# Performance work log

Hardware: AMD Instinct MI355X
Metric: run time of the kernel (lower is better)

## Reference

```python
"""One inference step (1 trunk layer) of a hybrid causal decoder with parallel head groups.

Layer (sandwich RMSNorm + adaLN conditioning on every sub-layer):
  mod = silu(c) @ w_ada + b_ada -> (shift1, scale1, gate1, shift2, scale2, gate2)
  h   = RMSNorm_pre_mix(x) * (1 + scale1) + shift1
  [v_pool | x_conv | B | C] = h @ w_in                         (single combined input projection)
  mixer A (multi-scale pooling, 4 channel groups, trailing windows 2/4/8/16):
      y_A = pool_scale * groupwise_linear(mean_window(v_pool) - v_pool)
  mixer B (short gated conv, 8 heads x 64 channels): y_B = B * dwconv3_causal(C * x_conv)
  x   = x + gate1 * RMSNorm_post_mix([y_A | y_B] @ w_out)     (single output projection)
  h2  = RMSNorm_pre_ffn(x) * (1 + scale2) + shift2
  u   = dwconv3_causal(h2 @ ffn_w_up);  [a | b] = u
  x   = x + gate2 * RMSNorm_post_ffn((silu(a) * b) @ ffn_w_down)

Inputs:
  x_prompt (BATCH, SEQ, D_MODEL), x_sample (DEC_BATCH, DEC_SEQ, D_MODEL)
  state_pool (DEPTH, DEC_BATCH, POOL_BUF, D_POOL)   last 15 pooling-mixer input rows
  state_conv (DEPTH, DEC_BATCH, CONV_W-1, D_CONV)   last 2 rows of C*x_conv
  state_ffn  (DEPTH, DEC_BATCH, CONV_W-1, 2*D_FF)   last 2 up-projected FFN rows
  c_prompt (BATCH, D_MODEL), c_sample (DEC_BATCH, D_MODEL), then per-layer weights (leading DEPTH axis).
Outputs (tuple):
  y_prompt (BATCH, SEQ, D_MODEL), y_sample (DEC_BATCH, DEC_SEQ, D_MODEL),
  new_pool_prompt (DEPTH, BATCH, POOL_BUF, D_POOL), new_conv_prompt (DEPTH, BATCH, CONV_W-1, D_CONV),
  new_ffn_prompt (DEPTH, BATCH, CONV_W-1, 2*D_FF),
  new_pool_sample (DEPTH, DEC_BATCH, POOL_BUF, D_POOL), new_conv_sample (DEPTH, DEC_BATCH, CONV_W-1, D_CONV),
  new_ffn_sample (DEPTH, DEC_BATCH, CONV_W-1, 2*D_FF)
"""
import jax, jax.numpy as jnp
from jax import lax

D_MODEL = 1024
BATCH = 8
SEQ = 2048
DEPTH = 1
DEC_BATCH = 128
DEC_SEQ = 4
PAST_LEN = 16384

D_MIX = D_MODEL
D_POOL = D_MIX // 2
D_CONV = D_MIX - D_POOL
POOL_WINDOWS = (2, 4, 8, 16)
N_POOL_GROUPS = len(POOL_WINDOWS)
POOL_GC = D_POOL // N_POOL_GROUPS
POOL_BUF = max(POOL_WINDOWS) - 1
CONV_W = 3
D_FF = 2816
D_IN_PROJ = D_POOL + 3 * D_CONV
RMS_EPS = 1e-6


def rmsnorm(x, g):
    xf = x.astype(jnp.float32)
    r = xf * lax.rsqrt(jnp.mean(xf * xf, axis=-1, keepdims=True) + RMS_EPS)
    return (r * g.astype(jnp.float32)).astype(x.dtype)


def causal_dwconv(p, w):
    T = p.shape[1] - (CONV_W - 1)
    out = p[:, 0:T] * w[0]
    for k in range(1, CONV_W):
        out = out + p[:, k:k + T] * w[k]
    return out


def pool_mixer(p, pos0, pool_w, pool_scale):
    T = p.shape[1] - POOL_BUF
    pf = p.astype(jnp.float32)
    cs = jnp.concatenate([jnp.zeros_like(pf[:, :1]), jnp.cumsum(pf, axis=1)], axis=1)
    cur = pf[:, POOL_BUF:]
    t = jnp.arange(T, dtype=jnp.int32)
    outs = []
    for g, w in enumerate(POOL_WINDOWS):
        sl = slice(g * POOL_GC, (g + 1) * POOL_GC)
        s = cs[:, POOL_BUF + 1:POOL_BUF + 1 + T, sl] - cs[:, POOL_BUF + 1 - w:POOL_BUF + 1 - w + T, sl]
        cnt = jnp.minimum(w, pos0 + t + 1).astype(jnp.float32)[None, :, None]
        outs.append(s / cnt - cur[..., sl])
    d = jnp.stack(outs, axis=2).astype(p.dtype)
    y = jnp.einsum('btgc,gcd->btgd', d, pool_w)
    return y.reshape(y.shape[0], T, D_POOL) * pool_scale


def trunk_layer(x, c, pool_buf, conv_buf, ffn_buf, pos0, w_ada, b_ada, g_pre_mix, g_post_mix,
                g_pre_ffn, g_post_ffn, w_in, pool_w, pool_scale, conv_w, w_out,
                ffn_w_up, ffn_conv_w, ffn_w_down):
    mod = (jax.nn.silu(c) @ w_ada + b_ada)[:, None, :]
    sh1, sc1, gt1, sh2, sc2, gt2 = jnp.split(mod, 6, axis=-1)
    h = rmsnorm(x, g_pre_mix) * (1 + sc1) + sh1
    proj = h @ w_in
    v_pool, x_conv, gate_b, gate_c = jnp.split(
        proj, [D_POOL, D_POOL + D_CONV, D_POOL + 2 * D_CONV], axis=-1)
    pool_in = jnp.concatenate([pool_buf, v_pool], axis=1)
    y_pool = pool_mixer(pool_in, pos0, pool_w, pool_scale)
    conv_in = jnp.concatenate([conv_buf, gate_c * x_conv], axis=1)
    y_conv = gate_b * causal_dwconv(conv_in, conv_w)
    mix = jnp.concatenate([y_pool, y_conv], axis=-1) @ w_out
    x = x + gt1 * rmsnorm(mix, g_post_mix)
    h2 = rmsnorm(x, g_pre_ffn) * (1 + sc2) + sh2
    up = h2 @ ffn_w_up
    ffn_in = jnp.concatenate([ffn_buf, up], axis=1)
    a, b = jnp.split(causal_dwconv(ffn_in, ffn_conv_w), 2, axis=-1)
    f = (jax.nn.silu(a) * b) @ ffn_w_down
    x = x + gt2 * rmsnorm(f, g_post_ffn)
    return x, pool_in[:, -POOL_BUF:], conv_in[:, -(CONV_W - 1):], ffn_in[:, -(CONV_W - 1):]


def setup_inputs(seed: int = 0) -> dict:
    key = jax.random.key(seed)
    ks = jax.random.split(key, 24)
    f32 = jnp.float32
    nrm = lambda k, s, sc: jax.random.normal(k, s, f32) * sc
    return {
        'x_prompt': nrm(ks[0], (BATCH, SEQ, D_MODEL), 1.0),
        'x_sample': nrm(ks[1], (DEC_BATCH, DEC_SEQ, D_MODEL), 1.0),
        'state_pool': nrm(ks[2], (DEPTH, DEC_BATCH, POOL_BUF, D_POOL), 1.0),
        'state_conv': nrm(ks[3], (DEPTH, DEC_BATCH, CONV_W - 1, D_CONV), 1.0),
        'state_ffn': nrm(ks[4], (DEPTH, DEC_BATCH, CONV_W - 1, 2 * D_FF), 1.0),
        'c_prompt': nrm(ks[5], (BATCH, D_MODEL), 1.0),
        'c_sample': nrm(ks[6], (DEC_BATCH, D_MODEL), 1.0),
        'w_ada': nrm(ks[7], (DEPTH, D_MODEL, 6 * D_MODEL), 0.02),
        'b_ada': nrm(ks[8], (DEPTH, 6 * D_MODEL), 0.02),
        'g_pre_mix': 1.0 + nrm(ks[9], (DEPTH, D_MODEL), 0.05),
        'g_post_mix': 1.0 + nrm(ks[10], (DEPTH, D_MODEL), 0.05),
        'g_pre_ffn': 1.0 + nrm(ks[11], (DEPTH, D_MODEL), 0.05),
        'g_post_ffn': 1.0 + nrm(ks[12], (DEPTH, D_MODEL), 0.05),
        'w_in': nrm(ks[13], (DEPTH, D_MODEL, D_IN_PROJ), D_MODEL ** -0.5),
        'pool_w': nrm(ks[14], (DEPTH, N_POOL_GROUPS, POOL_GC, POOL_GC), POOL_GC ** -0.5),
        'pool_scale': 1.0 + nrm(ks[15], (DEPTH, D_POOL), 0.1),
        'conv_w': nrm(ks[16], (DEPTH, CONV_W, D_CONV), CONV_W ** -0.5),
        'w_out': nrm(ks[17], (DEPTH, D_MIX, D_MODEL), D_MIX ** -0.5),
        'ffn_w_up': nrm(ks[18], (DEPTH, D_MODEL, 2 * D_FF), D_MODEL ** -0.5),
        'ffn_conv_w': nrm(ks[19], (DEPTH, CONV_W, 2 * D_FF), CONV_W ** -0.5),
        'ffn_w_down': nrm(ks[20], (DEPTH, D_FF, D_MODEL), D_FF ** -0.5),
    }


def reference(x_prompt, x_sample, state_pool, state_conv, state_ffn, c_prompt, c_sample,
              w_ada, b_ada, g_pre_mix, g_post_mix, g_pre_ffn, g_post_ffn, w_in, pool_w,
              pool_scale, conv_w, w_out, ffn_w_up, ffn_conv_w, ffn_w_down):
    xp, xs = x_prompt, x_sample
    npp, ncp, nfp, nps, ncs, nfs = [], [], [], [], [], []
    for l in range(DEPTH):
        wl = (w_ada[l], b_ada[l], g_pre_mix[l], g_post_mix[l], g_pre_ffn[l], g_post_ffn[l],
              w_in[l], pool_w[l], pool_scale[l], conv_w[l], w_out[l],
              ffn_w_up[l], ffn_conv_w[l], ffn_w_down[l])
        zp = jnp.zeros((xp.shape[0], POOL_BUF, D_POOL), xp.dtype)
        zc = jnp.zeros((xp.shape[0], CONV_W - 1, D_CONV), xp.dtype)
        zf = jnp.zeros((xp.shape[0], CONV_W - 1, 2 * D_FF), xp.dtype)
        xp, sp, sc, sf = trunk_layer(xp, c_prompt, zp, zc, zf, 0, *wl)
        npp.append(sp); ncp.append(sc); nfp.append(sf)
        xs, sp2, sc2, sf2 = trunk_layer(xs, c_sample, state_pool[l], state_conv[l], state_ffn[l],
                                        PAST_LEN, *wl)
        nps.append(sp2); ncs.append(sc2); nfs.append(sf2)
    return (xp, xs, jnp.stack(npp), jnp.stack(ncp), jnp.stack(nfp),
            jnp.stack(nps), jnp.stack(ncs), jnp.stack(nfs))
```

## Files before the change

kernel.hip:

```cpp
#include <hip/hip_runtime.h>
#include <hip/hip_cooperative_groups.h>
#include <cstdio>
#include <cstdint>
namespace cg = cooperative_groups;
namespace pg8 {
#define PG8_LAS __attribute__((address_space(3)))
typedef unsigned short bf16_t;
typedef short bf16x8 __attribute__((ext_vector_type(8)));
typedef float f32x4 __attribute__((ext_vector_type(4)));
typedef unsigned u32x4 __attribute__((ext_vector_type(4)));
constexpr int BM = 256, BK = 64, HALF = 128, HTB = HALF * BK * 2  , STAGE_BYTES = 8 * HTB, NXCD = 8, WGM = 8;

__host__ __device__ __forceinline__ int lds_byte(int r, int c) { const int st = (r >> 4) * 2 + (c >> 5), rr = r & 15, cc = c & 31, ob = rr * 64 + cc * 2; return st * 1024 + (ob ^ (((ob >> 9) & 1) << 5)); }
__host__ __device__ __forceinline__ void stage_rc(int b, int& R, int& C) { const int st = b / 1024, sb = b % 1024, swz = sb ^ (((sb >> 9) & 1) << 5); R = (st >> 1) * 16 + swz / 64; C = (st & 1) * 32 + (swz % 64) / 2; }
__host__ __device__ __forceinline__ int perm32(int rho) { const int n = rho >> 4, i = rho & 15; return 8 * (i >> 2) + 4 * n + (i & 3); }

struct Unit { int pm, pn, ks; };
struct Gemm { const bf16_t* A; const bf16_t* Bt; int M, N, K; int P = 0; };

struct StaticOrder {
    int nM, nN, nwg, G, c;
    __host__ __device__ void init(int M, int N, int G_, int c_) { nM = M / BM; nN = N / BM; nwg = nM * nN; G = G_; c = c_; }
    __host__ __device__ bool next(int i, Unit& u) const {
        const long L = (long)i * G + c; if (L >= nwg) return false;
// ... 4 lines not shown
    __device__ __forceinline__ void a_ready(const Unit&) const {}
    __device__ __forceinline__ void done(const Unit&) const {}
};

__device__ __forceinline__ unsigned cvt_pk_bf16(float lo, float hi) { unsigned r; asm volatile("v_cvt_pk_bf16_f32 %0, %1, %2" : "=v"(r) : "v"(lo), "v"(hi)); return r; }
typedef float f32x2 __attribute__((ext_vector_type(2)));
__device__ __forceinline__ f32x2 gelu_pk(f32x2 v) {
    const f32x2 av = __builtin_elementwise_abs(v), d = av * 0.2316418882f + 1.0f;
    f32x2 t; t.x = __builtin_amdgcn_rcpf(d.x); t.y = __builtin_amdgcn_rcpf(d.y);
    f32x2 q = t * 0.5307027145f + (-0.7265760135f); q = q * t + 0.7107068705f; q = q * t + (-0.142248368f); q = q * t + 0.127414796f; q = q * t;
    const f32x2 s = (v * v) * (-0.72134752044f);
    f32x2 e; e.x = __builtin_amdgcn_exp2f(s.x); e.y = __builtin_amdgcn_exp2f(s.y);
    const f32x2 m = v * (q * e), r = v - m;
    f32x2 o; o.x = v.x < 0.f ? m.x : r.x; o.y = v.y < 0.f ? m.y : r.y; return o;
}

template <int ACT  > struct EpiBf16 {
    static constexpr bool PERM = true, AFTER_DRAIN = false; static_assert(ACT == 0 || ACT == 1, "EpiBf16: ACT is 0 (none) or 1 (gelu_pk)");
    bf16_t* O; int ldc; const float* bias; int split_cols; size_t split_stride; float scale0;
    __device__ __forceinline__ void operator()(const f32x4 (&acc)[2][2][4][2], const Unit& u, int wr, int wc, int fr, int fq) const {
        const int row0 = u.pm * BM + wr * 64 + fr; int colt = u.pn * BM; bf16_t* base = O;
        float sc = 1.f; if (split_cols) { const int t = colt / split_cols; base += (size_t)t * split_stride; colt -= t * split_cols; if (t == 0) sc = scale0; }
        const int col0 = colt + wc * 32 + 8 * fq, bcol0 = u.pn * BM + wc * 32 + 8 * fq;
        f32x4 bv[2][2];
#pragma unroll
        for (int bj = 0; bj < 2; ++bj)
#pragma unroll
            for (int n = 0; n < 2; ++n) bv[bj][n] = bias ? *(const f32x4*)(bias + bcol0 + bj * HALF + 4 * n) : (f32x4){0.f, 0.f, 0.f, 0.f};
#pragma unroll
        for (int ai = 0; ai < 2; ++ai)
#pragma unroll
            for (int m = 0; m < 4; ++m) { bf16_t* rowp = base + (size_t)(row0 + ai * HALF + m * 16) * ldc + col0;
#pragma unroll
                for (int bj = 0; bj < 2; ++bj) { f32x4 v0 = acc[ai][bj][m][0] + bv[bj][0], v1 = acc[ai][bj][m][1] + bv[bj][1];
                    if (ACT == 1) { f32x2 a = gelu_pk((f32x2){v0[0], v0[1]}), b = gelu_pk((f32x2){v0[2], v0[3]}), c = gelu_pk((f32x2){v1[0], v1[1]}), d = gelu_pk((f32x2){v1[2], v1[3]});
                        v0 = (f32x4){a.x, a.y, b.x, b.y}; v1 = (f32x4){c.x, c.y, d.x, d.y}; }
                    v0 = v0 * sc; v1 = v1 * sc; u32x4 w; w.x = cvt_pk_bf16(v0[0], v0[1]); w.y = cvt_pk_bf16(v0[2], v0[3]); w.z = cvt_pk_bf16(v1[0], v1[1]); w.w = cvt_pk_bf16(v1[2], v1[3]);
                    *(u32x4*)(rowp + bj * HALF) = w; } }
    }
};
struct EpiF32 {
    static constexpr bool PERM = false, AFTER_DRAIN = false;
    float* O; int ldc;
    __device__ __forceinline__ void operator()(const f32x4 (&acc)[2][2][4][2], const Unit& u, int wr, int wc, int fr, int fq) const {
        const int row0 = u.pm * BM + wr * 64 + fr, col0 = u.pn * BM + wc * 32 + 4 * fq;
#pragma unroll
        for (int ai = 0; ai < 2; ++ai)
#pragma unroll
            for (int m = 0; m < 4; ++m) { float* rowp = O + (size_t)(row0 + ai * HALF + m * 16) * ldc + col0;
#pragma unroll
                for (int bj = 0; bj < 2; ++bj)
#pragma unroll
                    for (int n = 0; n < 2; ++n) *(f32x4*)(rowp + bj * HALF + n * 16) = acc[ai][bj][m][n]; }
    }
};
__device__ __forceinline__ f32x4 shfl4(f32x4 v, int src) { f32x4 r; r.x = __shfl(v.x, src); r.y = __shfl(v.y, src); r.z = __shfl(v.z, src); r.w = __shfl(v.w, src); return r; }
template <int N> __device__ __forceinline__ float dpp_ror(float v) { return __builtin_bit_cast(float, __builtin_amdgcn_mov_dpp(__builtin_bit_cast(int, v), 0x120 + N, 0xf, 0xf, true)); }
template <int N> __device__ __forceinline__ f32x4 ror4(f32x4 v) { f32x4 r; r.x = dpp_ror<N>(v.x); r.y = dpp_ror<N>(v.y); r.z = dpp_ror<N>(v.z); r.w = dpp_ror<N>(v.w); return r; }
template <int N> __device__ __forceinline__ float dpp_shr_old(float old, float v) { return __builtin_bit_cast(float, __builtin_amdgcn_update_dpp(__builtin_bit_cast(int, old), __builtin_bit_cast(int, v), 0x110 + N, 0xf, 0xf, false)); }
template <int N> __device__ __forceinline__ f32x4 shr4(f32x4 old, f32x4 v) { f32x4 r; r.x = dpp_shr_old<N>(old.x, v.x); r.y = dpp_shr_old<N>(old.y, v.y); r.z = dpp_shr_old<N>(old.z, v.z); r.w = dpp_shr_old<N>(old.w, v.w); return r; }
struct EpiUpGate {
    static constexpr bool PERM = true, AFTER_DRAIN = false;
    bf16_t* G; const float* cw; const float* st; float* nfp; float* nfs; float* edge; PG8_LAS float* eb;
    __device__ __forceinline__ void operator()(const f32x4 (&acc)[2][2][4][2], const Unit& u, int wr, int wc, int fr, int fq) const {
        const int lane = fq * 16 + fr;
        const int tc0 = wc * 32 + 8 * fq, j0 = u.pn * 128 + tc0;
        const int src1 = (lane & 48) | ((fr + 15) & 15), src2 = (lane & 48) | ((fr + 14) & 15);
        const bool sample = u.pm >= 64;
        PG8_LAS float* wl = eb + 2048;
        { const int t_ = (int)threadIdx.x; if (t_ < 256) { const int c_ = (t_ < 128 ? 0 : 2816 - 128) + u.pn * 128 + t_;
#pragma unroll
            for (int k = 0; k < 3; ++k) wl[k * 256 + t_] = cw[k * 5632 + c_]; } }
        if (!sample && fr >= 14) {
#pragma unroll
            for (int ai = 0; ai < 2; ++ai)
#pragma unroll
                for (int bj = 0; bj < 2; ++bj)
#pragma unroll
                    for (int n = 0; n < 2; ++n) *(PG8_LAS f32x4*)(eb + ((2 * ai + wr) * 2 + (fr - 14)) * 256 + 128 * bj + tc0 + 4 * n) = acc[ai][bj][3][n];
        }
        asm volatile("s_waitcnt lgkmcnt(0)" ::: "memory"); __builtin_amdgcn_s_barrier(); asm volatile("" ::: "memory");
#pragma unroll
        for (int ai = 0; ai < 2; ++ai) {
            const int blk = 2 * ai + wr;
#pragma unroll
            for (int m = 0; m < 4; ++m) {
                const int r = 128 * ai + 64 * wr + 16 * m + fr;
                int wo = tc0; asm volatile("" : "+v"(wo));
                f32x4 uu[2][2];
#pragma unroll
                for (int bj = 0; bj < 2; ++bj)
#pragma unroll
                    for (int n = 0; n < 2; ++n) {
                        const f32x4 x = acc[ai][bj][m][n];
                        f32x4 p1, p2;
                        if (!sample) {
                            if (m > 0) {
                                const f32x4 xp = acc[ai][bj][m > 0 ? m - 1 : 0][n];
                                p1 = shr4<1>(ror4<1>(xp), x); p2 = shr4<2>(ror4<2>(xp), x);
                            } else {
                                f32x4 b1 = (f32x4){0.f, 0.f, 0.f, 0.f}, b2 = b1;
                                if (blk > 0) { b1 = *(const PG8_LAS f32x4*)(eb + ((blk - 1) * 2 + 1) * 256 + 128 * bj + tc0 + 4 * n);
                                               b2 = *(const PG8_LAS f32x4*)(eb + ((blk - 1) * 2 + (fr == 0 ? 0 : 1)) * 256 + 128 * bj + tc0 + 4 * n); }
                                p1 = shr4<1>(b1, x); p2 = shr4<2>(b2, x);
                            }
                        } else {
// ... 285 lines not shown
            PG8_WAIT_L(8); PG8_BAR; PG8_WAIT_L(0); PG8_MMA(0, 0, At, B0); PG8_BAR; PG8_SCHED;
            PG8_LDB(B1, 1, 1); PG8_STAGE(PG8_SB(1, 0), b3, voffB);
            PG8_BAR; PG8_WAIT_L(0); PG8_MMA(0, 1, At, B1); PG8_BAR;
            PG8_LDA(At, 1, 1); PG8_STAGE(PG8_SA(1, 0), a3, voffA);
            PG8_BAR; PG8_WAIT_L(0); PG8_MMA(1, 0, At, B0); PG8_BAR; PG8_SCHED;
            PG8_STAGE(PG8_SB(1, 1), b3 + hstep, voffB);
            PG8_WAIT_V(6); PG8_BAR; PG8_MMA(1, 1, At, B1); PG8_BAR;
            }
        }
        if constexpr (ALIGN_EPI) { if (wr == 0) PG8_BAR; }
        if constexpr (!Epi::AFTER_DRAIN) { E(acc, cur, wr, wc, fr, fq); S.done(cur); }
        if (!has_next) break;
#pragma unroll
        for (int a = 0; a < 2; ++a)
#pragma unroll
            for (int b = 0; b < 2; ++b)
#pragma unroll
                for (int m = 0; m < 4; ++m)
#pragma unroll
                    for (int n = 0; n < 2; ++n) acc[a][b][m][n] = (f32x4){0.f, 0.f, 0.f, 0.f};
        cur = nxt; cA = nA; cB = nB; ++ui;
        if constexpr (ALIGN_EPI) { if (wr == 1) PG8_BAR; }
    }
    PG8_WAIT_V(0);
    if constexpr (!ALIGN_EPI) { if (wr == 0) PG8_BAR; }
    PG8_BAR;
    if constexpr (Epi::AFTER_DRAIN) { E.fused(acc, cur, wr, wc, fr, fq, lds, wid, lane); S.done(cur); }
#undef PG8_SA
#undef PG8_SB
#undef PG8_STAGE
#undef PG8_LDA
#undef PG8_LDB
#undef PG8_MMA
#undef PG8_WAIT_V
#undef PG8_WAIT_L
#undef PG8_BAR
#undef PG8_SCHED
}
}
#define LAS __attribute__((address_space(3)))
typedef unsigned short bf16;
typedef unsigned v4u __attribute__((ext_vector_type(4)));
typedef unsigned v2u __attribute__((ext_vector_type(2)));
typedef float f32x4 __attribute__((ext_vector_type(4)));
typedef float f32x2v __attribute__((ext_vector_type(2)));
typedef short bf16x8 __attribute__((ext_vector_type(8)));
#ifndef REPMASK
#define REPMASK 0
#endif
#ifndef MK_COOP
#define MK_COOP 1
#endif
constexpr int NWAVES = 8, NPHASE = 10;
constexpr int MP = 16384, MS = 512, M = MP + MS, D = 1024, DIN = 2048, DFF = 2816, DUP = 5632, NBATCH = 136, NMOD = 6144;
constexpr float EPS = 1e-6f;
constexpr size_t MiB = 1u << 20;
constexpr size_t WS_CTL = 0, CTL_ZERO_BYTES = 1 * MiB, WS_MOD = 1 * MiB, WS_WIN = 5 * MiB, WS_WOUT = 9 * MiB, WS_WUP = 11 * MiB, WS_WDN = 22 * MiB, WS_EDGE = 28 * MiB,
                 WS_H = 34 * MiB, WS_DY = 67 * MiB, WS_PROJ = 100 * MiB, WS_MIX = 100 * MiB, WS_G = 67 * MiB, WS_F = 160 * MiB, WS_XB = 228 * MiB, WS_PART = 200 * MiB  , WS_X1 = 168 * MiB  , WS_END = 256 * MiB;
constexpr int CNT_BANK_WORDS = 64 * 64;
constexpr size_t O_Y = 0, O_NPP = 17301504, O_NCP = 17362944, O_NFP = 17371136, O_NPS = 17461248, O_NCS = 18444288, O_NFS = 18575360, O_END = 20017152;
constexpr int RING_BYTES = 131072, EB_OFF = 131072, LDS_BYTES = 147456;
#define LDS_WAIT() asm volatile("s_waitcnt lgkmcnt(0)" ::: "memory")

__device__ __forceinline__ unsigned f2bf(float f) { unsigned u = __builtin_bit_cast(unsigned, f); return (u + 0x7fffu + ((u >> 16) & 1u)) >> 16; }
__device__ __forceinline__ unsigned pk2(float lo, float hi) { unsigned r; asm("v_cvt_pk_bf16_f32 %0, %1, %2" : "=v"(r) : "v"(lo), "v"(hi)); return r; }
__device__ __forceinline__ void unpack8(v4u v, float (&f)[8]) {
    f[0] = __builtin_bit_cast(float, v.x << 16); f[1] = __builtin_bit_cast(float, v.x & 0xffff0000u);
    f[2] = __builtin_bit_cast(float, v.y << 16); f[3] = __builtin_bit_cast(float, v.y & 0xffff0000u);
    f[4] = __builtin_bit_cast(float, v.z << 16); f[5] = __builtin_bit_cast(float, v.z & 0xffff0000u);
    f[6] = __builtin_bit_cast(float, v.w << 16); f[7] = __builtin_bit_cast(float, v.w & 0xffff0000u);
}
__device__ __forceinline__ v4u pack8(const float (&f)[8]) { v4u o; o.x = pk2(f[0], f[1]); o.y = pk2(f[2], f[3]); o.z = pk2(f[4], f[5]); o.w = pk2(f[6], f[7]); return o; }
__device__ __forceinline__ float wave_sum(float v) {
#pragma unroll
    for (int o = 1; o < 64; o <<= 1) v += __shfl_xor(v, o);
    return v;
}
__device__ __forceinline__ float silu_f(float a) { return a * __builtin_amdgcn_rcpf(1.0f + __expf(-a)); }

struct Args { const float* in[21]; float* out; unsigned char* ws; int ph_lo, ph_hi; };
enum { I_XP = 0, I_XS, I_SPOOL, I_SCONV, I_SFFN, I_CP, I_CS, I_WADA, I_BADA, I_GPREMIX, I_GPOSTMIX, I_GPREFFN, I_GPOSTFFN, I_WIN, I_POOLW, I_POOLS, I_CONVW, I_WOUT, I_WUP, I_FCONVW, I_WDN };

__device__ __forceinline__ const float* xrow(const Args& a, int m) { return m < MP ? a.in[I_XP] + (size_t)m * D : a.in[I_XS] + (size_t)(m - MP) * D; }
__device__ __forceinline__ int batch_of(int m) { return m < MP ? (m >> 11) : 8 + ((m - MP) >> 2); }

__device__ __forceinline__ void tr_item(const float* W, int ldw, int k0, int n0, bf16* WT, int ldt, int drow0, int dk0, LAS float* scr, int lane) {
    float tv[64];
#pragma unroll
    for (int i = 0; i < 64; ++i) tv[i] = W[(size_t)(k0 + i) * ldw + n0 + lane];
    __builtin_amdgcn_sched_barrier(0);
#pragma unroll
    for (int i = 0; i < 64; ++i) scr[i * 65 + lane] = tv[i];
    LDS_WAIT(); asm volatile("" ::: "memory");
    const int c = lane & 7;
#pragma unroll
    for (int j = 0; j < 8; ++j) { const int n = (lane >> 3) + 8 * j; const LAS float* sp = scr + (8 * c) * 65 + n;
        v4u o; o.x = pk2(sp[0 * 65], sp[1 * 65]); o.y = pk2(sp[2 * 65], sp[3 * 65]); o.z = pk2(sp[4 * 65], sp[5 * 65]); o.w = pk2(sp[6 * 65], sp[7 * 65]);
        *(v4u*)(WT + (size_t)(drow0 + n) * ldt + dk0 + 8 * c) = o; }
    LDS_WAIT(); asm volatile("" ::: "memory");
}

__device__ __forceinline__ void weight_items(const Args& a, LAS unsigned char* lds, int lane, int wave, int it0, int step, int cnt, int lim);
__device__ __forceinline__ void p0_prologue(const Args& a, LAS unsigned char* lds, int tid, int lane, int wave) {
    unsigned char* ws = a.ws;
    bf16* Win_t = (bf16*)(ws + WS_WIN); bf16* Wout_t = (bf16*)(ws + WS_WOUT); bf16* Wup_t = (bf16*)(ws + WS_WUP); bf16* Wdn_t = (bf16*)(ws + WS_WDN);
    float* mod = (float*)(ws + WS_MOD);
// ... 48 lines not shown
#pragma unroll
                        for (int cb = 0; cb < 2; ++cb)
#pragma unroll
                            for (int e = 0; e < 4; ++e) slot[((rb * 2 + cb) * 4 + e) * 64 + lane] = acc[rb][cb][e];
                }
                __syncthreads();
                if (wave < st) {
#pragma unroll
                    for (int rb = 0; rb < 9; ++rb)
#pragma unroll
                        for (int cb = 0; cb < 2; ++cb)
#pragma unroll
                            for (int e = 0; e < 4; ++e) acc[rb][cb][e] += slot[((rb * 2 + cb) * 4 + e) * 64 + lane];
                }
                __syncthreads();
            }
            if (wave == 0) {
#pragma unroll
                for (int rb = 0; rb < 9; ++rb) { const int row = rb * 16 + fr, col = n0 + 8 * fq;
                    const f32x4 lo = (f32x4){acc[rb][0][0], acc[rb][1][0], acc[rb][0][1], acc[rb][1][1]} + *(const f32x4*)(a.in[I_BADA] + col);
                    const f32x4 hi = (f32x4){acc[rb][0][2], acc[rb][1][2], acc[rb][0][3], acc[rb][1][3]} + *(const f32x4*)(a.in[I_BADA] + col + 4);
                    if (row < NBATCH) { *(f32x4*)(mod + (size_t)row * NMOD + col) = lo; *(f32x4*)(mod + (size_t)row * NMOD + col + 4) = hi; } }
            }
            __syncthreads();
        }
    }
    if (G == 256) { if (blockIdx.x >= 192) weight_items(a, lds, lane, wave, ((int)blockIdx.x - 192) * 8 + wave, 512, 6, 2688); }
    else weight_items(a, lds, lane, wave, gw, NGW, (4800 + NGW - 1) / NGW, 4800);
}

__device__ __forceinline__ void weight_items(const Args& a, LAS unsigned char* lds, int lane, int wave, int it0, int step, int cnt, int lim) {
    unsigned char* ws = a.ws;
    bf16* Win_t = (bf16*)(ws + WS_WIN); bf16* Wout_t = (bf16*)(ws + WS_WOUT); bf16* Wup_t = (bf16*)(ws + WS_WUP); bf16* Wdn_t = (bf16*)(ws + WS_WDN);
    LAS float* scr = (LAS float*)(lds + wave * 17408);
    constexpr int I_FOLD = 2048, I_IN = 16 * 32, I_OUT = 8 * 16, I_UP = 16 * 88;
        for (int ii = 0; ii < cnt; ++ii) {
            int r = it0 + ii * step; if (r >= lim) break;
            if (r < I_FOLD) {
                const int k0 = (r >> 6) * 16, n0 = (r & 63) * 16, gb = (k0 >> 7) * 128, rr = lane & 15, q = lane >> 4;
                f32x4 pw[8], ps[8]; float wo[32];
                const f32x4* pwp = (const f32x4*)(a.in[I_POOLW] + (size_t)(k0 + rr) * 128 + q * 32); const f32x4* psp = (const f32x4*)(a.in[I_POOLS] + gb + q * 32);
#pragma unroll
                for (int i = 0; i < 8; ++i) { pw[i] = pwp[i]; ps[i] = psp[i]; }
#pragma unroll
                for (int sidx = 0; sidx < 32; ++sidx) wo[sidx] = a.in[I_WOUT][(size_t)(gb + q * 32 + sidx) * D + n0 + rr];
                __builtin_amdgcn_sched_barrier(0);
                f32x4 acc = (f32x4){0.f, 0.f, 0.f, 0.f};
#pragma unroll
                for (int sidx = 0; sidx < 32; ++sidx) acc = __builtin_amdgcn_mfma_f32_16x16x4f32(pw[sidx >> 2][sidx & 3], ps[sidx >> 2][sidx & 3] * wo[sidx], acc, 0, 0, 0);
                v2u o; o.x = pk2(acc[0], acc[1]); o.y = pk2(acc[2], acc[3]);
                *(v2u*)(Wout_t + (size_t)(n0 + rr) * D + k0 + 4 * q) = o;
                continue;
            } r -= I_FOLD;
            if (r < I_IN) { const int kb = r / 32, nb = r % 32; tr_item(a.in[I_WIN], DIN, 64 * kb, 64 * nb, Win_t, D, 64 * nb, 64 * kb, scr, lane); continue; } r -= I_IN;
            if (r < I_OUT) { const int kb = r / 16, nb = r % 16; tr_item(a.in[I_WOUT] + (size_t)512 * D, D, 64 * kb, 64 * nb, Wout_t, D, 64 * nb, 512 + 64 * kb, scr, lane); continue; } r -= I_OUT;
            if (r < I_UP) { const int kb = r / 88, nb = r % 88, n0 = 64 * nb;
                const int drow0 = n0 < DFF ? (n0 / 128) * 256 + (n0 % 128) : ((n0 - DFF) / 128) * 256 + 128 + ((n0 - DFF) % 128);
                tr_item(a.in[I_WUP], DUP, 64 * kb, n0, Wup_t, D, drow0, 64 * kb, scr, lane); continue; } r -= I_UP;
            { const int kb = r / 16, nb = r % 16; tr_item(a.in[I_WDN], D, 64 * kb, 64 * nb, Wdn_t, DFF, 64 * nb, 64 * kb, scr, lane); }
        }
}

__device__ __forceinline__ void p1_norm(const Args& a, int lane, int wave) {
    bf16* H = (bf16*)(a.ws + WS_H); const float* mod = (const float*)(a.ws + WS_MOD);
    const int gw = blockIdx.x * NWAVES + wave, NGW = gridDim.x * NWAVES;
    for (int mb = gw; mb < M; mb += 4 * NGW) {
        f32x4 v[4][4];
#pragma unroll
        for (int r = 0; r < 4; ++r) { const int m = mb + r * NGW; const float* xr = xrow(a, m < M ? m : mb);
#pragma unroll
            for (int j = 0; j < 4; ++j) v[r][j] = *(const f32x4*)(xr + 4 * lane + 256 * j); }
        __builtin_amdgcn_sched_barrier(0);
#pragma unroll
        for (int r = 0; r < 4; ++r) {
            const int m = mb + r * NGW; if (m >= M) break;
            const float* md = mod + (size_t)batch_of(m) * NMOD;
            float ss = 0.f;
#pragma unroll
            for (int j = 0; j < 4; ++j) ss += (v[r][j].x * v[r][j].x + v[r][j].y * v[r][j].y) + (v[r][j].z * v[r][j].z + v[r][j].w * v[r][j].w);
            const float rstd = 1.0f / sqrtf(wave_sum(ss) * (1.0f / D) + EPS);
#pragma unroll
            for (int j = 0; j < 4; ++j) { const int col = 4 * lane + 256 * j;
                const f32x4 g = *(const f32x4*)(a.in[I_GPREMIX] + col), sc = *(const f32x4*)(md + 1024 + col), sh = *(const f32x4*)(md + col);
                const f32x4 o = v[r][j] * rstd * g * (1.0f + sc) + sh;
                v2u w; w.x = pk2(o.x, o.y); w.y = pk2(o.z, o.w); *(v2u*)(H + (size_t)m * D + col) = w; }
        }
    }
}

__device__ __forceinline__ void ldpart8(const float* part, size_t sstride, int nsl, size_t off, float (&v)[8]) {
    f32x4 a = (f32x4){0.f, 0.f, 0.f, 0.f}, b = a;
    for (int sl = 0; sl < nsl; ++sl) { a += *(const f32x4*)(part + sl * sstride + off); b += *(const f32x4*)(part + sl * sstride + off + 4); }
    v[0] = a.x; v[1] = a.y; v[2] = a.z; v[3] = a.w; v[4] = b.x; v[5] = b.y; v[6] = b.z; v[7] = b.w;
}
__device__ __forceinline__ void st8(float* o, const float (&v)[8]) { *(f32x4*)o = (f32x4){v[0], v[1], v[2], v[3]}; *(f32x4*)(o + 4) = (f32x4){v[4], v[5], v[6], v[7]}; }
__device__ __forceinline__ void ld8(const float* p, float (&v)[8]) { const f32x4 a = *(const f32x4*)p, b = *(const f32x4*)(p + 4); v[0] = a.x; v[1] = a.y; v[2] = a.z; v[3] = a.w; v[4] = b.x; v[5] = b.y; v[6] = b.z; v[7] = b.w; }
template <int W>
__device__ __forceinline__ void pool_pair(const bf16* PROJ, bf16* DY, float* npp, const int (&rows)[2], int j0, bool hasB) {
    v4u cv[2], hv[2][W - 1];
#pragma unroll
    for (int r = 0; r < 2; ++r) { const int t = rows[r] & 2047; const bf16* pr = PROJ + (size_t)rows[r] * DIN + j0; cv[r] = *(const v4u*)pr;
#pragma unroll
        for (int i = 1; i < W; ++i) hv[r][i - 1] = *(const v4u*)(pr - (size_t)(i <= t ? i : 0) * DIN); }
    __builtin_amdgcn_sched_barrier(0);
#pragma unroll
    for (int r = 0; r < 2; ++r) { if (r == 1 && !hasB) break;
        const int m = rows[r], b = m >> 11, t = m & 2047; float cur[8], s[8];
        unpack8(cv[r], cur);
#pragma unroll
        for (int e = 0; e < 8; ++e) s[e] = cur[e];
#pragma unroll
        for (int i = 1; i < W; ++i) { float tmp[8]; unpack8(hv[r][i - 1], tmp);
#pragma unroll
            for (int e = 0; e < 8; ++e) s[e] += (i <= t) ? tmp[e] : 0.f; }
        const float inv = 1.0f / (float)((t + 1) < W ? (t + 1) : W); float d[8];
        if (t >= 2033) st8(npp + (size_t)(b * 15 + (t - 2033)) * 512 + j0, cur);
#pragma unroll
        for (int e = 0; e < 8; ++e) d[e] = s[e] * inv - cur[e];
        *(v4u*)(DY + (size_t)m * D + j0) = pack8(d); }
}
__device__ __forceinline__ void p3_mixer(const Args& a, int tid) {
    const bf16* PROJ = (const bf16*)(a.ws + WS_PROJ); bf16* DY = (bf16*)(a.ws + WS_DY);
    const float* PART = (const float*)(a.ws + WS_PART); constexpr size_t PS = (size_t)MS * DIN;
    float* npp = a.out + O_NPP; float* ncp = a.out + O_NCP; float* nps = a.out + O_NPS; float* ncs = a.out + O_NCS;
    const long NT = (long)gridDim.x * 512;
    for (long it = (long)blockIdx.x * 512 + tid; it < (long)MP * 128; it += 2 * NT) {
        const int q = (int)(it & 127), mA = (int)(it >> 7); const bool hasB = (it + NT) < (long)MP * 128; const int mB = hasB ? (int)((it + NT) >> 7) : mA;
        const int mm[2] = {mA, mB};
        if (q < 64) {
            const int g = mA & 3, j0 = g * 128 + (q & 15) * 8;
            const int rows[2] = {(mA & ~3) + (q >> 4), (mB & ~3) + (q >> 4)};
            if (g == 0) pool_pair<2>(PROJ, DY, npp, rows, j0, hasB);
            else if (g == 1) pool_pair<4>(PROJ, DY, npp, rows, j0, hasB);
            else if (g == 2) pool_pair<8>(PROJ, DY, npp, rows, j0, hasB);
            else pool_pair<16>(PROJ, DY, npp, rows, j0, hasB);
        } else {
            const int j0 = 8 * (q - 64);
            v4u rx[2][3], rc[2][3], rb[2];
#pragma unroll
            for (int r = 0; r < 2; ++r) { const int t = mm[r] & 2047; const bf16* pr = PROJ + (size_t)mm[r] * DIN + j0; rb[r] = *(const v4u*)(pr + 1024);
#pragma unroll
                for (int k = 0; k < 3; ++k) { const int kk = t >= k ? k : 0; rx[r][k] = *(const v4u*)(pr - (size_t)kk * DIN + 512); rc[r][k] = *(const v4u*)(pr - (size_t)kk * DIN + 1536); } }
            const float* cwp = a.in[I_CONVW] + j0; float w0[8], w1[8], w2[8];
            ld8(cwp, w0); ld8(cwp + 512, w1); ld8(cwp + 1024, w2);
            __builtin_amdgcn_sched_barrier(0);
#pragma unroll
            for (int r = 0; r < 2; ++r) { if (r == 1 && !hasB) break;
                const int m = mm[r], b = m >> 11, t = m & 2047; float bv[8], cx[3][8], y[8];
                unpack8(rb[r], bv);
#pragma unroll
                for (int k = 0; k < 3; ++k) { float x2[8], c2[8]; unpack8(rx[r][k], x2); unpack8(rc[r][k], c2);
#pragma unroll
                    for (int e = 0; e < 8; ++e) cx[k][e] = t >= k ? c2[e] * x2[e] : 0.f; }
#pragma unroll
                for (int e = 0; e < 8; ++e) y[e] = bv[e] * (w0[e] * cx[2][e] + w1[e] * cx[1][e] + w2[e] * cx[0][e]);
                *(v4u*)(DY + (size_t)m * D + 512 + j0) = pack8(y);
                if (t >= 2046) st8(ncp + (size_t)(b * 2 + t - 2046) * 512 + j0, cx[0]); }
        }
    }
    for (long it = (long)MP * 128 + (long)blockIdx.x * 512 + tid; it < (long)M * 128; it += NT) {
        const int m = (int)(it >> 7), q = (int)(it & 127);
        {
            const int sr = m - MP, b = sr >> 2, t = sr & 3;
            if (q < 64) {
                const int j0 = 8 * q, w = 2 << (j0 >> 7);
                float cur[8], s[8];
                ldpart8(PART, PS, 4, (size_t)sr * DIN + j0, cur);
#pragma unroll
                for (int e = 0; e < 8; ++e) s[e] = cur[e];
                for (int i = 1; i < w; ++i) { float tmp[8];
                    if (t - i >= 0) ldpart8(PART, PS, 4, (size_t)(sr - i) * DIN + j0, tmp); else ld8(a.in[I_SPOOL] + (size_t)(b * 15 + 15 + t - i) * 512 + j0, tmp);
#pragma unroll
                    for (int e = 0; e < 8; ++e) s[e] += tmp[e]; }
                st8(nps + (size_t)(b * 15 + 11 + t) * 512 + j0, cur);
                for (int i = t; i < 11; i += 4) { float tmp[8]; ld8(a.in[I_SPOOL] + (size_t)(b * 15 + i + 4) * 512 + j0, tmp); st8(nps + (size_t)(b * 15 + i) * 512 + j0, tmp); }
                const float inv = 1.0f / (float)w; float d[8];
#pragma unroll
                for (int e = 0; e < 8; ++e) d[e] = s[e] * inv - cur[e];
                *(v4u*)(DY + (size_t)m * D + j0) = pack8(d);
            } else {
                const int j0 = 8 * (q - 64);
                float xv[8], bv[8], cv[8], cx[3][8];
                ldpart8(PART, PS, 4, (size_t)sr * DIN + 1024 + j0, bv);
#pragma unroll
                for (int k = 0; k < 3; ++k) {
                    if (t - k >= 0) { ldpart8(PART, PS, 4, (size_t)(sr - k) * DIN + 512 + j0, xv); ldpart8(PART, PS, 4, (size_t)(sr - k) * DIN + 1536 + j0, cv);
#pragma unroll
                        for (int e = 0; e < 8; ++e) cx[k][e] = cv[e] * xv[e]; }
                    else ld8(a.in[I_SCONV] + (size_t)(b * 2 + 2 + t - k) * 512 + j0, cx[k]);
                }
                const float* cwp = a.in[I_CONVW] + j0; float w0[8], w1[8], w2[8], y[8];
                ld8(cwp, w0); ld8(cwp + 512, w1); ld8(cwp + 1024, w2);
#pragma unroll
                for (int e = 0; e < 8; ++e) y[e] = bv[e] * (w0[e] * cx[2][e] + w1[e] * cx[1][e] + w2[e] * cx[0][e]);
                *(v4u*)(DY + (size_t)m * D + 512 + j0) = pack8(y);
                if (t >= 2) st8(ncs + (size_t)(b * 2 + t - 2) * 512 + j0, cx[0]);
            }
        }
    }
}

__device__ __forceinline__ void p5_rowwise1(const Args& a, int lane, int wave, unsigned* done_cnt) {
    const float* MIX = (const float*)(a.ws + WS_MIX); bf16* H = (bf16*)(a.ws + WS_H); const float* mod = (const float*)(a.ws + WS_MOD); float* Y = a.out + O_Y;
    const int gw = blockIdx.x * NWAVES + wave, NGW = gridDim.x * NWAVES;
    int m0 = MP + gw, mstep = NGW;
    if (gridDim.x == 256) { m0 = blockIdx.x >= 192 ? MP + ((int)blockIdx.x - 192) * NWAVES + wave : M; mstep = M; }
    for (int m = m0; m < M; m += mstep) {
        const float* xr = xrow(a, m); const float* md = mod + (size_t)batch_of(m) * NMOD; const float* mr = (const float*)(a.ws + WS_PART) + (size_t)(m - MP) * D;
        f32x4 v[4]; float ss = 0.f;
#pragma unroll
        for (int j = 0; j < 4; ++j) { v[j] = (*(const f32x4*)(mr + 4 * lane + 256 * j) + *(const f32x4*)(mr + (size_t)MS * D + 4 * lane + 256 * j)) + (*(const f32x4*)(mr + 2 * (size_t)MS * D + 4 * lane + 256 * j) + *(const f32x4*)(mr + 3 * (size_t)MS * D + 4 * lane + 256 * j)); ss += (v[j].x * v[j].x + v[j].y * v[j].y) + (v[j].z * v[j].z + v[j].w * v[j].w); }
        const float r1 = 1.0f / sqrtf(wave_sum(ss) * (1.0f / D) + EPS);
        float s2 = 0.f;
#pragma unroll
        for (int j = 0; j < 4; ++j) { const int col = 4 * lane + 256 * j;
            const f32x4 x = *(const f32x4*)(xr + col), g = *(const f32x4*)(a.in[I_GPOSTMIX] + col), gt = *(const f32x4*)(md + 2048 + col);
            v[j] = x + gt * (v[j] * r1 * g);
            *(f32x4*)(Y + (size_t)m * D + col) = v[j];
            s2 += (v[j].x * v[j].x + v[j].y * v[j].y) + (v[j].z * v[j].z + v[j].w * v[j].w); }
        const float r2 = 1.0f / sqrtf(wave_sum(s2) * (1.0f / D) + EPS);
#pragma unroll
        for (int j = 0; j < 4; ++j) { const int col = 4 * lane + 256 * j;
            const f32x4 g = *(const f32x4*)(a.in[I_GPREFFN] + col), sc = *(const f32x4*)(md + 4096 + col), sh = *(const f32x4*)(md + 3072 + col);
            const f32x4 o = v[j] * r2 * g * (1.0f + sc) + sh;
            v2u w; w.x = pk2(o.x, o.y); w.y = pk2(o.z, o.w); *(v2u*)(H + (size_t)m * D + col) = w; }
        __threadfence();
        if (lane == 0) __hip_atomic_fetch_add(done_cnt, 1u, __ATOMIC_RELAXED, __HIP_MEMORY_SCOPE_AGENT);
    }
}

__device__ __forceinline__ void fixup_tile(const Args& a, int pm, int tid) {
    if ((pm & 7) == 0 || pm >= 64) return;
    const float* edge = (const float*)(a.ws + WS_EDGE); bf16* Gb = (bf16*)(a.ws + WS_G); const float* cw = a.in[I_FCONVW];
    for (int idx = tid; idx < DFF; idx += 512) {
        const int pn = idx >> 7, rho = idx & 127;
        const float* et = edge + (size_t)(pm * 22 + pn) * 1024; const float* eb = edge + (size_t)((pm - 1) * 22 + pn) * 1024 + 512;
        float u0[2], u1[2];
#pragma unroll
        for (int h = 0; h < 2; ++h) { const int tc = rho + 128 * h, c = h * DFF + idx;
// ... 104 lines not shown
        if ((++sp & 255u) == 0u) { if (xb_ld(&bar[XB_TMO])) break; if (sp > XB_SPIN_CAP) { atomicAdd(&bar[XB_TMO], 1u); break; } }
    }
    nloc = mine > 0u ? mine : 1u; nx = cnt > 0u ? cnt : 1u;
}

__device__ __forceinline__ void xcd_barrier(const XcdBarrier& b) {
    asm volatile("s_waitcnt vmcnt(0)" ::: "memory");
    __syncthreads();
    if (threadIdx.x == 0) {
        unsigned* bar = b.bar;
        __builtin_amdgcn_s_waitcnt(0);
        unsigned nloc = b.st[0], nx = b.st[1];
        if (nloc == 0u) { xcd_barrier_complete(bar, b.x, nloc, nx); b.st[0] = nloc; b.st[1] = nx; }
        const unsigned old = xb_add(&bar[XB_XSUB(b.x)], 1u);
        const unsigned gen = old / nloc;
        if (old + 1u == (gen + 1u) * nloc) {
            __builtin_amdgcn_fence(__ATOMIC_RELEASE, "agent");
            asm volatile("s_waitcnt vmcnt(0)" ::: "memory");
            const unsigned og = xb_add(&bar[XB_TOP], 1u);
            const unsigned tg = og / nx;
            if (og + 1u == (tg + 1u) * nx) xb_add(&bar[XB_TOPGEN], 1u);
            else XB_SPIN(xb_ld(&bar[XB_TOPGEN]) == tg, bar);
            __builtin_amdgcn_fence(__ATOMIC_ACQUIRE, "agent");
            xb_add(&bar[XB_XGEN(b.x)], 1u);
            asm volatile("s_waitcnt vmcnt(0)" ::: "memory");
        } else {
            XB_SPIN(xb_ld(&bar[XB_XGEN(b.x)]) == gen, bar);
            __builtin_amdgcn_fence(__ATOMIC_ACQUIRE, "agent");
            asm volatile("s_waitcnt vmcnt(0)" ::: "memory");
        }
    }
    __syncthreads();
}

__global__ void __launch_bounds__(NWAVES * 64, 2) fwd_mk(Args args) {
    extern __shared__ __attribute__((aligned(16))) unsigned char lds_raw[];
    LAS unsigned char* lds = (LAS unsigned char*)lds_raw;
    const int tid = threadIdx.x, lane = tid & 63, wave = __builtin_amdgcn_readfirstlane(tid >> 6);
    const int lo = args.ph_lo, hi = args.ph_hi, G = gridDim.x;
    unsigned char* ws = args.ws;
#define IN(k) (lo <= (k) && (k) < hi)
#define REP(k) for (int rep_ = 0; rep_ <= ((REPMASK >> (k)) & 1); ++rep_)
#define SEAM(k) do { if (IN(k) && IN((k) + 1)) xcd_barrier(bar); } while (0)
    volatile LAS unsigned* MISC = (volatile LAS unsigned*)(lds + EB_OFF + 12288);
    if (tid < 2) MISC[tid] = 0u;
    __syncthreads();
    XcdBarrier bar; bar.bar = (unsigned*)(ws + WS_CTL) + 16384; bar.x = 0; bar.st = MISC;
    if (hi - lo > 1) bar = xcd_barrier_post((unsigned*)(ws + WS_CTL) + 16384, MISC);
    if (lo < -1) cg::this_grid().sync();
    if (IN(0)) { p0_prologue(args, lds, tid, lane, wave); } SEAM(0);
    if (IN(1)) { p1_norm(args, lane, wave); } SEAM(1);
    if (IN(2)) {
        pg8::Gemm g{(const bf16*)(ws + WS_H), (const bf16*)(ws + WS_WIN), MP, DIN, D}; pg8::StaticOrder S; S.init(MP, DIN, G, (int)blockIdx.x);
        pg8::EpiBf16<0> E{(bf16*)(ws + WS_PROJ), DIN, nullptr, 0, 0, 1.f};
        pg8::gemm_phase<pg8::EpiBf16<0>, pg8::StaticOrder, true, true>(lds, g, S, E);
        { pg8::Gemm gs{(const bf16*)(ws + WS_H), (const bf16*)(ws + WS_WIN), M, DIN, 256, D}; pg8::SliceOrder Ss{DIN / 256, 4, (int)blockIdx.x};
          pg8::EpiF32Part Es{(float*)(ws + WS_PART), DIN, (size_t)MS * DIN};
          pg8::gemm_phase<pg8::EpiF32Part, pg8::SliceOrder, true, true>(lds, gs, Ss, Es); }
        if (G == 256 && blockIdx.x >= 64) weight_items(args, lds, lane, wave, 2688 + ((int)blockIdx.x - 64) * 8 + wave, 1536, 1, 4096);
    } SEAM(2);
    if (IN(3)) { p3_mixer(args, tid); } SEAM(3);
    if (IN(4)) {
        { pg8::Gemm g{(const bf16*)(ws + WS_DY), (const bf16*)(ws + WS_WOUT), MP, D, D}; pg8::StaticOrder S; S.init(MP, D, G, (int)blockIdx.x);
          unsigned* ctl = (unsigned*)(ws + WS_CTL); unsigned* xb = (unsigned*)(ws + WS_XB);
          pg8::PanelRms st1{xb, ctl, EPS}, st2{xb + 65536, ctl + CNT_BANK_WORDS, EPS};
          pg8::EpiMixNorm E{args.in[I_XP], (bf16*)(ws + WS_X1), (bf16*)(ws + WS_H), (const float*)(ws + WS_MOD), args.in[I_GPOSTMIX], args.in[I_GPREFFN], st1, st2};
          if (G == 256) pg8::gemm_phase<pg8::EpiMixNorm, pg8::StaticOrder, false, true>(lds, g, S, E); }
        __syncthreads();
        { pg8::Gemm gs{(const bf16*)(ws + WS_DY), (const bf16*)(ws + WS_WOUT), M, D, 256, D}; pg8::SliceOrder Ss{D / 256, 4, (int)blockIdx.x};
          pg8::EpiF32Part Es{(float*)(ws + WS_PART), D, (size_t)MS * D};
          pg8::gemm_phase<pg8::EpiF32Part, pg8::SliceOrder, true, true>(lds, gs, Ss, Es); }
        if (G == 256 && blockIdx.x >= 32) weight_items(args, lds, lane, wave, 4096 + ((int)blockIdx.x - 32) * 8 + wave, 1792, 1, 4800);
    } SEAM(4);
    if (IN(6)) {
        unsigned* cnt5 = (unsigned*)(ws + WS_CTL) + 3 * CNT_BANK_WORDS + 64;
        p5_rowwise1(args, lane, wave, cnt5);
        pg8::Gemm g{(const bf16*)(ws + WS_H), (const bf16*)(ws + WS_WUP), M, DUP, D}; pg8::UpOrder S; S.init(M, DUP, G, (int)blockIdx.x); S.ready = cnt5; S.need = MS;
        pg8::EpiUpGate E{(bf16*)(ws + WS_G), args.in[I_FCONVW], args.in[I_SFFN], args.out + O_NFP, args.out + O_NFS, (float*)(ws + WS_EDGE), (LAS float*)(lds + EB_OFF)};
        pg8::gemm_phase<pg8::EpiUpGate, pg8::UpOrder, true, true>(lds, g, S, E);
    } SEAM(6);
    if (IN(8)) {
        { pg8::Gemm g{(const bf16*)(ws + WS_G), (const bf16*)(ws + WS_WDN), MP, D, DFF}; pg8::StaticOrder S; S.init(MP, D, G, (int)blockIdx.x);
          { pg8::Unit u; for (int i = 0; S.next(i, u); ++i) fixup_tile(args, u.pm, tid); asm volatile("s_waitcnt vmcnt(0)" ::: "memory"); __syncthreads(); }
          pg8::PanelRms st{(unsigned*)(ws + WS_XB) + 131072, (unsigned*)(ws + WS_CTL) + 2 * CNT_BANK_WORDS, EPS};
          pg8::EpiFfnNorm E{(const bf16*)(ws + WS_X1), args.out + O_Y, (const float*)(ws + WS_MOD), args.in[I_GPOSTFFN], st};
          if (G == 256) pg8::gemm_phase<pg8::EpiFfnNorm, pg8::StaticOrder, false, true>(lds, g, S, E); }
        __syncthreads();
        { pg8::Gemm gs{(const bf16*)(ws + WS_G), (const bf16*)(ws + WS_WDN), M, D, 256, DFF}; pg8::SliceOrder Ss{D / 256, 11, (int)blockIdx.x};
          pg8::EpiF32Part Es{(float*)(ws + WS_PART), D, (size_t)MS * D};
          pg8::gemm_phase<pg8::EpiF32Part, pg8::SliceOrder, true, true>(lds, gs, Ss, Es); }
    } SEAM(8);
    if (IN(9)) { const int gw = blockIdx.x * NWAVES + wave; p9_rows(args, lane, MP + gw, M, G * NWAVES); }
#undef IN
#undef SEAM
}

extern "C" void kernel_launch(void* const* d_in, const int* in_sizes, int n_in, void* d_out, int out_size, void* d_ws, size_t ws_size, hipStream_t stream) {
    static int grid = 0;
    if (grid == 0) {
        if (n_in != 21 || out_size != (int)O_END || ws_size < WS_END) { fprintf(stderr, "kernel_launch: unexpected shapes (n_in %d out %d ws %zu)\n", n_in, out_size, ws_size); grid = -1; return; }
        int dev = 0, cus = 0, per_cu = 0;
        hipGetDevice(&dev); hipDeviceGetAttribute(&cus, hipDeviceAttributeMultiprocessorCount, dev);
        if (hipFuncSetAttribute((const void*)fwd_mk, hipFuncAttributeMaxDynamicSharedMemorySize, LDS_BYTES) != hipSuccess) { fprintf(stderr, "kernel_launch: hipFuncSetAttribute failed\n"); grid = -1; return; }
        if (hipOccupancyMaxActiveBlocksPerMultiprocessor(&per_cu, (const void*)fwd_mk, NWAVES * 64, LDS_BYTES) != hipSuccess || per_cu < 1) { fprintf(stderr, "kernel_launch: occupancy query says %d\n", per_cu); per_cu = 1; }
        (void)hipGetLastError();
        grid = cus > 0 ? cus : 256;
    }
    if (grid < 0) return;
// ... 14 lines not shown
```

Measured before the change: 662.8 us.

## Fuse C*x_conv product into input-projection epilogue and shrink projection buffer

Reorders the transposed w_in columns so x_conv and C tiles are interleaved within the same GEMM output tile. The epilogue then multiplies them and stores C*x_conv directly, writing a 1536-wide bf16 projection instead of 2048 wide. The mixer phase reads one tensor instead of two for the conv path, and the sample path's partial-sum indexing is updated to the new column layout. This cuts global write and read traffic between the projection GEMM and the mixer, in exchange for more complex column remapping and rounding the product to bf16 in a different order.

```diff
diff --git a/kernel.hip b/kernel.hip
--- a/kernel.hip
+++ b/kernel.hip
@@ -80,6 +80,27 @@
                 for (int bj = 0; bj < 2; ++bj)
 #pragma unroll
                     for (int n = 0; n < 2; ++n) *(f32x4*)(rowp + bj * HALF + n * 16) = acc[ai][bj][m][n]; }
+    }
+};
+struct EpiProj {
+    static constexpr bool PERM = true, AFTER_DRAIN = false;
+    bf16_t* O;
+    __device__ __forceinline__ void operator()(const f32x4 (&acc)[2][2][4][2], const Unit& u, int wr, int wc, int fr, int fq) const {
+        const int row0 = u.pm * BM + wr * 64 + fr, cl = wc * 32 + 8 * fq;
+#pragma unroll
+        for (int ai = 0; ai < 2; ++ai)
+#pragma unroll
+            for (int m = 0; m < 4; ++m) { bf16_t* rowp = O + (size_t)(row0 + ai * HALF + m * 16) * 1536;
+                if (u.pn < 4) {
+#pragma unroll
+                    for (int bj = 0; bj < 2; ++bj) { const f32x4 v0 = acc[ai][bj][m][0], v1 = acc[ai][bj][m][1]; u32x4 w;
+                        w.x = cvt_pk_bf16(v0[0], v0[1]); w.y = cvt_pk_bf16(v0[2], v0[3]); w.z = cvt_pk_bf16(v1[0], v1[1]); w.w = cvt_pk_bf16(v1[2], v1[3]);
+                        *(u32x4*)(rowp + u.pn * BM + bj * HALF + cl) = w; }
+                } else {
+                    const f32x4 v0 = acc[ai][0][m][0] * acc[ai][1][m][0], v1 = acc[ai][0][m][1] * acc[ai][1][m][1]; u32x4 w;
+                    w.x = cvt_pk_bf16(v0[0], v0[1]); w.y = cvt_pk_bf16(v0[2], v0[3]); w.z = cvt_pk_bf16(v1[0], v1[1]); w.w = cvt_pk_bf16(v1[2], v1[3]);
+                    *(u32x4*)(rowp + 1024 + (u.pn - 4) * HALF + cl) = w;
+                } }
     }
 };
 __device__ __forceinline__ f32x4 shfl4(f32x4 v, int src) { f32x4 r; r.x = __shfl(v.x, src); r.y = __shfl(v.y, src); r.z = __shfl(v.z, src); r.w = __shfl(v.w, src); return r; }
@@ -471,6 +492,7 @@
 #define MK_COOP 1
 #endif
 constexpr int NWAVES = 8, NPHASE = 10;
+constexpr int PP = 1536;
 constexpr int MP = 16384, MS = 512, M = MP + MS, D = 1024, DIN = 2048, DFF = 2816, DUP = 5632, NBATCH = 136, NMOD = 6144;
 constexpr float EPS = 1e-6f;
 constexpr size_t MiB = 1u << 20;
@@ -625,7 +647,9 @@
                 *(v2u*)(Wout_t + (size_t)(n0 + rr) * D + k0 + 4 * q) = o;
                 continue;
             } r -= I_FOLD;
-            if (r < I_IN) { const int kb = r / 32, nb = r % 32; tr_item(a.in[I_WIN], DIN, 64 * kb, 64 * nb, Win_t, D, 64 * nb, 64 * kb, scr, lane); continue; } r -= I_IN;
+            if (r < I_IN) { const int kb = r / 32, nb = r % 32, n0 = 64 * nb;
+                const int jx = (n0 - 512) & 511, drow0 = n0 < 512 ? n0 : (n0 < 1024 ? 1024 + (jx >> 7) * 256 + (jx & 127) : (n0 < 1536 ? n0 - 512 : 1024 + (((n0 - 1536) >> 7) * 256) + 128 + ((n0 - 1536) & 127)));
+                tr_item(a.in[I_WIN], DIN, 64 * kb, n0, Win_t, D, drow0, 64 * kb, scr, lane); continue; } r -= I_IN;
             if (r < I_OUT) { const int kb = r / 16, nb = r % 16; tr_item(a.in[I_WOUT] + (size_t)512 * D, D, 64 * kb, 64 * nb, Wout_t, D, 64 * nb, 512 + 64 * kb, scr, lane); continue; } r -= I_OUT;
             if (r < I_UP) { const int kb = r / 88, nb = r % 88, n0 = 64 * nb;
                 const int drow0 = n0 < DFF ? (n0 / 128) * 256 + (n0 % 128) : ((n0 - DFF) / 128) * 256 + 128 + ((n0 - DFF) % 128);
@@ -672,9 +696,9 @@
 __device__ __forceinline__ void pool_pair(const bf16* PROJ, bf16* DY, float* npp, const int (&rows)[2], int j0, bool hasB) {
     v4u cv[2], hv[2][W - 1];
 #pragma unroll
-    for (int r = 0; r < 2; ++r) { const int t = rows[r] & 2047; const bf16* pr = PROJ + (size_t)rows[r] * DIN + j0; cv[r] = *(const v4u*)pr;
-#pragma unroll
-        for (int i = 1; i < W; ++i) hv[r][i - 1] = *(const v4u*)(pr - (size_t)(i <= t ? i : 0) * DIN); }
+    for (int r = 0; r < 2; ++r) { const int t = rows[r] & 2047; const bf16* pr = PROJ + (size_t)rows[r] * PP + j0; cv[r] = *(const v4u*)pr;
+#pragma unroll
+        for (int i = 1; i < W; ++i) hv[r][i - 1] = *(const v4u*)(pr - (size_t)(i <= t ? i : 0) * PP); }
     __builtin_amdgcn_sched_barrier(0);
 #pragma unroll
     for (int r = 0; r < 2; ++r) { if (r == 1 && !hasB) break;
@@ -709,11 +733,11 @@
             else pool_pair<16>(PROJ, DY, npp, rows, j0, hasB);
         } else {
             const int j0 = 8 * (q - 64);
-            v4u rx[2][3], rc[2][3], rb[2];
-#pragma unroll
-            for (int r = 0; r < 2; ++r) { const int t = mm[r] & 2047; const bf16* pr = PROJ + (size_t)mm[r] * DIN + j0; rb[r] = *(const v4u*)(pr + 1024);
-#pragma unroll
-                for (int k = 0; k < 3; ++k) { const int kk = t >= k ? k : 0; rx[r][k] = *(const v4u*)(pr - (size_t)kk * DIN + 512); rc[r][k] = *(const v4u*)(pr - (size_t)kk * DIN + 1536); } }
+            v4u rcx[2][3], rb[2];
+#pragma unroll
+            for (int r = 0; r < 2; ++r) { const int t = mm[r] & 2047; const bf16* pr = PROJ + (size_t)mm[r] * PP + j0; rb[r] = *(const v4u*)(pr + 512);
+#pragma unroll
+                for (int k = 0; k < 3; ++k) { const int kk = t >= k ? k : 0; rcx[r][k] = *(const v4u*)(pr - (size_t)kk * PP + 1024); } }
             const float* cwp = a.in[I_CONVW] + j0; float w0[8], w1[8], w2[8];
             ld8(cwp, w0); ld8(cwp + 512, w1); ld8(cwp + 1024, w2);
             __builtin_amdgcn_sched_barrier(0);
@@ -722,9 +746,9 @@
                 const int m = mm[r], b = m >> 11, t = m & 2047; float bv[8], cx[3][8], y[8];
                 unpack8(rb[r], bv);
 #pragma unroll
-                for (int k = 0; k < 3; ++k) { float x2[8], c2[8]; unpack8(rx[r][k], x2); unpack8(rc[r][k], c2);
-#pragma unroll
-                    for (int e = 0; e < 8; ++e) cx[k][e] = t >= k ? c2[e] * x2[e] : 0.f; }
+                for (int k = 0; k < 3; ++k) { float c2[8]; unpack8(rcx[r][k], c2);
+#pragma unroll
+                    for (int e = 0; e < 8; ++e) cx[k][e] = t >= k ? c2[e] : 0.f; }
 #pragma unroll
                 for (int e = 0; e < 8; ++e) y[e] = bv[e] * (w0[e] * cx[2][e] + w1[e] * cx[1][e] + w2[e] * cx[0][e]);
                 *(v4u*)(DY + (size_t)m * D + 512 + j0) = pack8(y);
@@ -754,10 +778,11 @@
             } else {
                 const int j0 = 8 * (q - 64);
                 float xv[8], bv[8], cv[8], cx[3][8];
-                ldpart8(PART, PS, 4, (size_t)sr * DIN + 1024 + j0, bv);
+                const int xcol = 1024 + (j0 >> 7) * 256 + (j0 & 127);
+                ldpart8(PART, PS, 4, (size_t)sr * DIN + 512 + j0, bv);
 #pragma unroll
                 for (int k = 0; k < 3; ++k) {
-                    if (t - k >= 0) { ldpart8(PART, PS, 4, (size_t)(sr - k) * DIN + 512 + j0, xv); ldpart8(PART, PS, 4, (size_t)(sr - k) * DIN + 1536 + j0, cv);
+                    if (t - k >= 0) { ldpart8(PART, PS, 4, (size_t)(sr - k) * DIN + xcol, xv); ldpart8(PART, PS, 4, (size_t)(sr - k) * DIN + xcol + 128, cv);
 #pragma unroll
                         for (int e = 0; e < 8; ++e) cx[k][e] = cv[e] * xv[e]; }
                     else ld8(a.in[I_SCONV] + (size_t)(b * 2 + 2 + t - k) * 512 + j0, cx[k]);
@@ -968,8 +993,8 @@
     if (IN(1)) { p1_norm(args, lane, wave); } SEAM(1);
     if (IN(2)) {
         pg8::Gemm g{(const bf16*)(ws + WS_H), (const bf16*)(ws + WS_WIN), MP, DIN, D}; pg8::StaticOrder S; S.init(MP, DIN, G, (int)blockIdx.x);
-        pg8::EpiBf16<0> E{(bf16*)(ws + WS_PROJ), DIN, nullptr, 0, 0, 1.f};
-        pg8::gemm_phase<pg8::EpiBf16<0>, pg8::StaticOrder, true, true>(lds, g, S, E);
+        pg8::EpiProj E{(bf16*)(ws + WS_PROJ)};
+        pg8::gemm_phase<pg8::EpiProj, pg8::StaticOrder, true, true>(lds, g, S, E);
         { pg8::Gemm gs{(const bf16*)(ws + WS_H), (const bf16*)(ws + WS_WIN), M, DIN, 256, D}; pg8::SliceOrder Ss{DIN / 256, 4, (int)blockIdx.x};
           pg8::EpiF32Part Es{(float*)(ws + WS_PART), DIN, (size_t)MS * DIN};
           pg8::gemm_phase<pg8::EpiF32Part, pg8::SliceOrder, true, true>(lds, gs, Ss, Es); }
```

Measured after the change: 647.9 us. 2.2% less time.
